# Optimization experiments

Measured on AMD Instinct MI355X. Metric: run time of the kernel, lower is better.

The kernel has to match this reference:

```python
import math
import jax, jax.numpy as jnp
from jax import lax
import numpy as np

D_MODEL = 2048
BATCH = 2
SEQ = 8192
DEPTH = 4

GRID_W = 64
CTX_LEN = 256
Q_BLOCK = 128
ROPE_BASE = 10000.0
EPS = 1e-6
N_EVEN = (DEPTH + 1) // 2
N_ODD = DEPTH // 2

A_HEADS = 8
A_Q_LORA = 768
A_KV_LORA = 512
A_NOPE = 128
A_ROPE = 64
A_V = 128
A_QK = A_NOPE + A_ROPE

B_HEADS = 8
B_DIM = 64
B_V = 2 * B_DIM

AB_SIZES = (A_Q_LORA, A_KV_LORA, A_ROPE, B_HEADS * 2 * B_DIM, B_HEADS * 2 * B_DIM, B_HEADS * B_V)
AB_IN = sum(AB_SIZES)
AB_OUT = A_HEADS * A_V + B_HEADS * B_V

C_HEADS = 16
C_KV_HEADS = 4
C_GROUP = C_HEADS // C_KV_HEADS
C_DIM = 128
C_IN = (C_HEADS + 2 * C_KV_HEADS) * C_DIM
C_OUT = C_HEADS * C_DIM

P_HEADS = 8
N_KEYS = 128
N_EXPERTS = N_KEYS * N_KEYS
P_DQ = 256
P_TOPK = 16
P_CHUNK = 128


def rmsnorm(x, g):
    xf = x.astype(jnp.float32)
    y = xf * lax.rsqrt(jnp.mean(xf * xf, axis=-1, keepdims=True) + EPS)
    return (y * g.astype(jnp.float32)).astype(x.dtype)


def modulate(h, shift, scale):
    return h * (1 + scale) + shift


def axial_angles(rows, rot_dim):
    n_freq = rot_dim // 4
    freqs = ROPE_BASE ** (-jnp.arange(n_freq, dtype=jnp.float32) / n_freq)
    row = jnp.broadcast_to(jnp.arange(rows, dtype=jnp.float32)[:, None], (rows, GRID_W)).reshape(-1)
    col = jnp.broadcast_to(jnp.arange(GRID_W, dtype=jnp.float32)[None, :], (rows, GRID_W)).reshape(-1)
    return row[:, None] * freqs, col[:, None] * freqs


def rope_half(x, ang):
    half = x.shape[-1] // 2
    a = ang.reshape((ang.shape[0],) + (1,) * (x.ndim - 3) + (ang.shape[-1],))
    cos = jnp.cos(a).astype(x.dtype)
    sin = jnp.sin(a).astype(x.dtype)
    x1, x2 = x[..., :half], x[..., half:]
    return jnp.concatenate([x1 * cos - x2 * sin, x1 * sin + x2 * cos], axis=-1)


def axial_rope(x, ang):
    row_ang, col_ang = ang
    half = x.shape[-1] // 2
    return jnp.concatenate([rope_half(x[..., :half], row_ang), rope_half(x[..., half:], col_ang)], axis=-1)


def sweep_query_blocks(fn, q):
    b, s = q.shape[:2]
    nb = s // Q_BLOCK
    blocks = jnp.moveaxis(q.reshape((b, nb, Q_BLOCK) + q.shape[2:]), 1, 0)
    out = lax.map(fn, blocks)
    return jnp.moveaxis(out, 0, 1).reshape((b, s) + out.shape[3:])


def attend(q, k, v, scale):
    s = jnp.einsum('bqhgd,bkhd->bhgqk', q, k).astype(jnp.float32) * scale
    p = jax.nn.softmax(s, axis=-1).astype(v.dtype)
    return jnp.einsum('bhgqk,bkhd->bqhgd', p, v)


def diff_attend(q, k, v, lam, scale):
    s = jnp.einsum('bqhmd,bkhmd->bhmqk', q, k).astype(jnp.float32) * scale
    p = jax.nn.softmax(s, axis=-1)
    w = (p[:, :, 0] - lam * p[:, :, 1]).astype(v.dtype)
    return jnp.einsum('bhqk,bkhd->bqhd', w, v)


def mixer_ab(h, hz, w_in, g_cq, w_uq, g_ckv, w_ukv, g_qn_a, g_kn_a, lam_vec, g_qn_b, g_kn_b, g_sub,
             w_out, ang_a, ang_b, lam_init, ctx_out):
    split_at = [int(i) for i in np.cumsum(AB_SIZES)[:-1]]

    def project(u):
        bsz, n = u.shape[:2]
        c_q, c_kv, k_rope, bq, bk, bv = jnp.split(u @ w_in, split_at, axis=-1)
        qa = rmsnorm((rmsnorm(c_q, g_cq) @ w_uq).reshape(bsz, n, A_HEADS, A_QK), g_qn_a)
        kv = (rmsnorm(c_kv, g_ckv) @ w_ukv).reshape(bsz, n, A_HEADS, A_NOPE + A_V)
        k_rope = jnp.broadcast_to(k_rope[:, :, None, :], (bsz, n, A_HEADS, A_ROPE))
        ka = rmsnorm(jnp.concatenate([kv[..., :A_NOPE], k_rope], axis=-1), g_kn_a)
        va = kv[..., A_NOPE:]
        qb = rmsnorm(bq.reshape(bsz, n, B_HEADS, 2, B_DIM), g_qn_b)
        kb = rmsnorm(bk.reshape(bsz, n, B_HEADS, 2, B_DIM), g_kn_b)
        vb = bv.reshape(bsz, n, B_HEADS, B_V)
        return qa, ka, va, qb, kb, vb

    def rope_mla(t):
        return jnp.concatenate([t[..., :A_NOPE], axial_rope(t[..., A_NOPE:], ang_a)], axis=-1)

    qa, ka, va, qb, kb, vb = project(h)
    qaz, kaz, vaz, qbz, kbz, vbz = project(hz)
    qa, ka = rope_mla(qa), rope_mla(ka)
    qb, kb = axial_rope(qb, ang_b), axial_rope(kb, ang_b)
    ka_all = jnp.concatenate([ka, kaz], axis=1)
    va_all = jnp.concatenate([va, vaz], axis=1)
    kb_all = jnp.concatenate([kb, kbz], axis=1)
    vb_all = jnp.concatenate([vb, vbz], axis=1)
    lv = lam_vec.astype(jnp.float32)
    lam = jnp.exp(jnp.sum(lv[0] * lv[1])) - jnp.exp(jnp.sum(lv[2] * lv[3])) + lam_init
    sa = A_QK ** -0.5
    sb = B_DIM ** -0.5

    def merge(oa, ob):
        bsz, n = oa.shape[:2]
        ob = rmsnorm(ob, g_sub) * (1.0 - lam_init)
        return jnp.concatenate([oa.reshape(bsz, n, -1), ob.reshape(bsz, n, -1)], axis=-1) @ w_out

    oa = sweep_query_blocks(lambda q: attend(q[:, :, :, None], ka_all, va_all, sa)[:, :, :, 0], qa)
    ob = sweep_query_blocks(lambda q: diff_attend(q, kb_all, vb_all, lam, sb), qb)
    out_x = merge(oa, ob)
    out_z = None
    if ctx_out:
        out_z = merge(attend(qaz[:, :, :, None], kaz, vaz, sa)[:, :, :, 0],
                      diff_attend(qbz, kbz, vbz, lam, sb))
    return out_x, out_z


def mixer_c(h, hz, w_in, g_qn, g_kn, w_out, ang, ctx_out):
    def project(u):
        bsz, n = u.shape[:2]
        p = u @ w_in
        q = p[..., :C_HEADS * C_DIM].reshape(bsz, n, C_KV_HEADS, C_GROUP, C_DIM)
        k = p[..., C_HEADS * C_DIM:(C_HEADS + C_KV_HEADS) * C_DIM].reshape(bsz, n, C_KV_HEADS, C_DIM)
        v = p[..., (C_HEADS + C_KV_HEADS) * C_DIM:].reshape(bsz, n, C_KV_HEADS, C_DIM)
        return rmsnorm(q, g_qn), rmsnorm(k, g_kn), v

    q, k, v = project(h)
    qz, kz, vz = project(hz)
    q, k = axial_rope(q, ang), axial_rope(k, ang)
    k_all = jnp.concatenate([k, kz], axis=1)
    v_all = jnp.concatenate([v, vz], axis=1)
    scale = C_DIM ** -0.5
    bsz, n = h.shape[:2]
    o = sweep_query_blocks(lambda qb: attend(qb, k_all, v_all, scale), q)
    out_x = o.reshape(bsz, n, C_OUT) @ w_out
    out_z = None
    if ctx_out:
        out_z = attend(qz, kz, vz, scale).reshape(bsz, hz.shape[1], C_OUT) @ w_out
    return out_x, out_z


def peer(h, w_pq, sub_keys, expert_u, expert_v):
    bsz, n, d = h.shape
    tokens = h.reshape(-1, P_CHUNK, d)

    def chunk(hc):
        q = (hc @ w_pq).reshape(P_CHUNK, P_HEADS, 2, P_DQ // 2)
        s = jnp.einsum('chpd,hpnd->chpn', q, sub_keys).astype(jnp.float32)
        s_top, i_top = lax.top_k(s, P_TOPK)
        cand = (s_top[:, :, 0, :, None] + s_top[:, :, 1, None, :]).reshape(P_CHUNK, P_HEADS, P_TOPK * P_TOPK)
        cand_idx = (i_top[:, :, 0, :, None] * N_KEYS + i_top[:, :, 1, None, :]).reshape(P_CHUNK, P_HEADS, P_TOPK * P_TOPK)
        best, pos = lax.top_k(cand, P_TOPK)
        idx = jnp.take_along_axis(cand_idx, pos, axis=-1)
        g = jax.nn.softmax(best, axis=-1)
        u = jnp.take(expert_u, idx, axis=0)
        a = jnp.einsum('cd,chkd->chk', hc, u).astype(jnp.float32)
        w = (g * jax.nn.gelu(a)).astype(h.dtype)
        vsel = jnp.take(expert_v, idx, axis=0)
        return jnp.einsum('chk,chkd->cd', w, vsel)

    return lax.map(chunk, tokens).reshape(bsz, n, d)


def setup_inputs(seed: int = 0) -> dict:
    key = jax.random.key(seed)
    ks = iter(jax.random.split(key, 40))
    f32 = jnp.float32

    def nrm(shape, scale):
        return jax.random.normal(next(ks), shape, f32) * scale

    def gain(shape):
        return 1.0 + 0.02 * jax.random.normal(next(ks), shape, f32)

    D = D_MODEL
    return {
        "x": nrm((BATCH, SEQ, D), 1.0),
        "c": nrm((BATCH, D), 1.0),
        "ctx": nrm((BATCH, CTX_LEN, D), 1.0),
        "c_ctx": nrm((D,), 1.0),
        "w_mod": nrm((DEPTH, D, 6 * D), 0.5 * D ** -0.5),
        "b_mod": nrm((DEPTH, 6 * D), 0.02),
        "g_norm1": gain((DEPTH, D)),
        "g_norm2": gain((DEPTH, D)),
        "w_in_ab": nrm((N_EVEN, D, AB_IN), D ** -0.5),
        "g_cq": gain((N_EVEN, A_Q_LORA)),
        "w_uq": nrm((N_EVEN, A_Q_LORA, A_HEADS * A_QK), A_Q_LORA ** -0.5),
        "g_ckv": gain((N_EVEN, A_KV_LORA)),
        "w_ukv": nrm((N_EVEN, A_KV_LORA, A_HEADS * (A_NOPE + A_V)), A_KV_LORA ** -0.5),
        "g_qn_a": gain((N_EVEN, A_QK)),
        "g_kn_a": gain((N_EVEN, A_QK)),
        "lam_vec": nrm((N_EVEN, 4, B_DIM), 0.1),
        "g_qn_b": gain((N_EVEN, B_DIM)),
        "g_kn_b": gain((N_EVEN, B_DIM)),
        "g_sub_b": gain((N_EVEN, B_V)),
        "w_out_ab": nrm((N_EVEN, AB_OUT, D), AB_OUT ** -0.5),
        "w_in_c": nrm((N_ODD, D, C_IN), D ** -0.5),
        "g_qn_c": gain((N_ODD, C_DIM)),
        "g_kn_c": gain((N_ODD, C_DIM)),
        "w_out_c": nrm((N_ODD, C_OUT, D), C_OUT ** -0.5),
        "w_pq": nrm((DEPTH, D, P_HEADS * P_DQ), D ** -0.5),
        "sub_keys": nrm((DEPTH, P_HEADS, 2, N_KEYS, P_DQ // 2), (P_DQ // 2) ** -0.5),
        "expert_u": nrm((DEPTH, N_EXPERTS, D), D ** -0.5),
        "expert_v": nrm((DEPTH, N_EXPERTS, D), (P_HEADS * P_TOPK) ** -0.5),
    }


def reference(x, c, ctx, c_ctx, w_mod, b_mod, g_norm1, g_norm2, w_in_ab, g_cq, w_uq, g_ckv, w_ukv,
              g_qn_a, g_kn_a, lam_vec, g_qn_b, g_kn_b, g_sub_b, w_out_ab, w_in_c, g_qn_c, g_kn_c,
              w_out_c, w_pq, sub_keys, expert_u, expert_v):
    seq = x.shape[1]
    rows = seq // GRID_W
    ang_a = axial_angles(rows, A_ROPE)
    ang_b = axial_angles(rows, B_DIM)
    ang_c = axial_angles(rows, C_DIM)
    z = ctx
    sc = jax.nn.silu(c)
    sz = jax.nn.silu(c_ctx)
    for layer in range(DEPTH):
        last = layer == DEPTH - 1
        e = layer // 2
        mod_x = (sc @ w_mod[layer] + b_mod[layer])[:, None, :]
        mod_z = sz @ w_mod[layer] + b_mod[layer]
        sh1, sc1, gt1, sh2, sc2, gt2 = jnp.split(mod_x, 6, axis=-1)
        zsh1, zsc1, zgt1, zsh2, zsc2, zgt2 = jnp.split(mod_z, 6, axis=-1)

        h = modulate(rmsnorm(x, g_norm1[layer]), sh1, sc1)
        hz = modulate(rmsnorm(z, g_norm1[layer]), zsh1, zsc1)
        if layer % 2 == 0:
            lam_init = 0.8 - 0.6 * math.exp(-0.3 * layer)
            out_x, out_z = mixer_ab(h, hz, w_in_ab[e], g_cq[e], w_uq[e], g_ckv[e], w_ukv[e],
                                    g_qn_a[e], g_kn_a[e], lam_vec[e], g_qn_b[e], g_kn_b[e],
                                    g_sub_b[e], w_out_ab[e], ang_a, ang_b, lam_init, not last)
        else:
            out_x, out_z = mixer_c(h, hz, w_in_c[e], g_qn_c[e], g_kn_c[e], w_out_c[e], ang_c, not last)
        x = x + gt1 * out_x
        x = x + gt2 * peer(modulate(rmsnorm(x, g_norm2[layer]), sh2, sc2),
                           w_pq[layer], sub_keys[layer], expert_u[layer], expert_v[layer])
        if not last:
            z = z + zgt1 * out_z
            z = z + zgt2 * peer(modulate(rmsnorm(z, g_norm2[layer]), zsh2, zsc2),
                                w_pq[layer], sub_keys[layer], expert_u[layer], expert_v[layer])
    return x
```

## Files before the change

kernel.hip:

```cpp
#include <hip/hip_runtime.h>
#include <stdint.h>
#include <stdio.h>

#ifndef MK_PER_PHASE_LAUNCH
#define MK_PER_PHASE_LAUNCH 0
#endif

#ifndef MLA_QL
#define MLA_QL 0
#endif
#ifndef GQA_QL
#define GQA_QL 0
#endif
#ifndef QKT_GRP
#define QKT_GRP 12
#endif
#ifndef MLA_SD
#define MLA_SD 1
#endif
#ifndef GQA_SD
#define GQA_SD 2
#endif
#ifndef ATT_SEL
#define ATT_SEL 3
#endif
#ifndef PH_DOUBLE
#define PH_DOUBLE 0u
#endif
#ifndef PH_MASK
#define PH_MASK 0xFFFFFFFFu
#endif
#define LAS __attribute__((address_space(3)))
typedef unsigned short bf16_t;
typedef short bf16x8 __attribute__((ext_vector_type(8)));
typedef short s16x4 __attribute__((ext_vector_type(4)));
typedef float f32x4 __attribute__((ext_vector_type(4)));
typedef float f32x2 __attribute__((ext_vector_type(2)));
typedef float f32x16 __attribute__((ext_vector_type(16)));
typedef unsigned u32x4 __attribute__((ext_vector_type(4)));
typedef unsigned u32x2 __attribute__((ext_vector_type(2)));
typedef __bf16 bf16x2_t __attribute__((ext_vector_type(2)));

constexpr int DM = 2048, NB = 2, SEQ = 8192, DEPTH = 4, CTXL = 256;
constexpr int TL = NB * SEQ;
constexpr int TZ = NB * CTXL;
constexpr int TT = TL + TZ;
constexpr int KPB = SEQ + CTXL;
constexpr int AB_IN = 4416, AB_INP = 4608;
constexpr int C_IN = 3072;
constexpr int NEXP = 16384;
constexpr float EPS = 1e-6f;
constexpr float LOG2E = 1.4426950408889634f;

constexpr size_t al256(size_t x) { return (x + 255) / 256 * 256; }
constexpr size_t WS_CTL = 0, CTL_BYTES = 1u << 20;
constexpr size_t WS_MOD = WS_CTL + CTL_BYTES;
constexpr size_t WS_TAB16 = WS_MOD + al256((size_t)4 * 3 * 12288 * 4);
constexpr size_t WS_TAB32 = WS_TAB16 + al256((size_t)128 * 16 * 2 * 4);
constexpr size_t WS_LAM = WS_TAB32 + al256((size_t)128 * 32 * 2 * 4);
constexpr size_t WS_WINAB = WS_LAM + 256;
constexpr size_t WS_WUQ = WS_WINAB + (size_t)2 * AB_INP * DM * 2;
constexpr size_t WS_WUKV = WS_WUQ + (size_t)2 * 1536 * 768 * 2;
constexpr size_t WS_WOUTAB = WS_WUKV + (size_t)2 * 2048 * 512 * 2;
constexpr size_t WS_WINC = WS_WOUTAB + (size_t)2 * DM * DM * 2;
constexpr size_t WS_WOUTC = WS_WINC + (size_t)2 * C_IN * DM * 2;
constexpr size_t WS_WPQ = WS_WOUTC + (size_t)2 * DM * DM * 2;
constexpr size_t WS_SUBK = WS_WPQ + (size_t)4 * DM * DM * 2;
constexpr size_t WS_EU = WS_SUBK + (size_t)4 * 8 * 2 * 128 * 128 * 2;
constexpr size_t WS_EV = WS_EU + (size_t)4 * NEXP * DM;
constexpr size_t WS_SU = WS_EV + (size_t)4 * NEXP * DM;
constexpr size_t WS_SV = WS_SU + (size_t)4 * NEXP * 4;
constexpr size_t WS_X = WS_SV + (size_t)4 * NEXP * 4;
constexpr size_t WS_H = WS_X + (size_t)TT * DM * 4;
constexpr size_t WS_P1 = WS_H + (size_t)TT * DM * 2;
constexpr size_t WS_QA = WS_P1 + (size_t)TT * AB_INP * 2;
constexpr size_t WS_KV = WS_QA + (size_t)TT * 1536 * 2;
constexpr size_t WS_Q1 = WS_KV + (size_t)TT * 2048 * 2;
constexpr size_t WS_K1 = WS_Q1 + (size_t)TT * 2048 * 2;
constexpr size_t WS_V1 = WS_K1 + (size_t)TT * 1536 * 2;
constexpr size_t WS_Q2 = WS_V1 + (size_t)TT * 1024 * 2;
constexpr size_t WS_K2 = WS_Q2 + (size_t)TT * 1024 * 2;
constexpr size_t WS_V2 = WS_K2 + (size_t)TT * 1024 * 2;
constexpr size_t WS_OF = WS_V2 + (size_t)TT * 1024 * 2;
constexpr size_t WS_AO = WS_OF + (size_t)TT * 3072 * 4;
constexpr size_t WS_PQ = WS_AO + (size_t)TT * DM * 2;
constexpr size_t WS_PIDX = WS_PQ + (size_t)TT * DM * 2;
constexpr size_t WS_PG = WS_PIDX + (size_t)TT * 128 * 4;
constexpr size_t WS_END = WS_PG + (size_t)TT * 128 * 4;

constexpr int LDS_MAIN = 157696;
constexpr int LDS_MISC = LDS_MAIN;
constexpr int LDS_BYTES = LDS_MAIN + 4096;

__device__ __forceinline__ unsigned cvt_pk_bf16(float lo, float hi) { unsigned r; asm("v_cvt_pk_bf16_f32 %0, %1, %2" : "=v"(r) : "v"(lo), "v"(hi)); return r; }
__device__ __forceinline__ float bf_lo(unsigned w) { return __uint_as_float(w << 16); }
__device__ __forceinline__ float bf_hi(unsigned w) { return __uint_as_float(w & 0xffff0000u); }
template <int M> __device__ __forceinline__ float swz_xor(float v) { return __int_as_float(__builtin_amdgcn_ds_swizzle(__float_as_int(v), (M << 10) | 0x1f)); }
__device__ __forceinline__ float xor32_partner(float v, int lane) {
    const auto rr = __builtin_amdgcn_permlane32_swap(__float_as_uint(v), __float_as_uint(v), false, false);
    return __uint_as_float(lane < 32 ? rr[1] : rr[0]);
}
// ... 472 lines not shown
typedef const __attribute__((address_space(4))) Params CParams;
struct Ctx {
    int tid, lane, wid, G, vcu, bx;
    unsigned char* ws; char* lds;
};

__device__ __forceinline__ void tconv(const Ctx& F, const float* src, bf16_t* dst, const float* gain, int nmat, int K, int N, int Npad) {
    float* tile = (float*)(F.lds + 32768);
    const int ntn = Npad / 64, ntk = K / 64, per = ntn * ntk, total = per * nmat;
    for (int it = F.vcu; it < total; it += F.G) {
        const int mat = it / per, rem = it % per, tn = rem / ntk, tk = rem % ntk, k0 = tk * 64, n0 = tn * 64;
        const float* s = src + (size_t)mat * K * N; bf16_t* d = dst + (size_t)mat * Npad * K;
        __syncthreads();
        { const int r = F.tid >> 4, c4 = (F.tid & 15) * 4;
#pragma unroll
          for (int i = 0; i < 2; ++i) { const int rr = r + i * 32; f32x4 v = (f32x4){0.f, 0.f, 0.f, 0.f};
              if (n0 + c4 < N) v = *(const f32x4*)(s + (size_t)(k0 + rr) * N + n0 + c4);
              tile[rr * 65 + c4 + 0] = v[0]; tile[rr * 65 + c4 + 1] = v[1]; tile[rr * 65 + c4 + 2] = v[2]; tile[rr * 65 + c4 + 3] = v[3]; } }
        __syncthreads();
        { const int n = F.tid >> 3, kc = (F.tid & 7) * 8; float v[8];
#pragma unroll
          for (int e = 0; e < 8; ++e) { v[e] = tile[(kc + e) * 65 + n]; if (gain) v[e] *= gain[(size_t)mat * K + k0 + kc + e]; }
          u32x4 w; w.x = cvt_pk_bf16(v[0], v[1]); w.y = cvt_pk_bf16(v[2], v[3]); w.z = cvt_pk_bf16(v[4], v[5]); w.w = cvt_pk_bf16(v[6], v[7]);
          *(u32x4*)(d + (size_t)(n0 + n) * K + k0 + kc) = w; }
    }
}
__device__ __forceinline__ void cvt_flat(const Ctx& F, const float* src, bf16_t* dst, size_t n8) {
    for (size_t i = (size_t)F.vcu * 512 + F.tid; i < n8; i += (size_t)F.G * 512) {
        const f32x4 a = *(const f32x4*)(src + i * 8), b = *(const f32x4*)(src + i * 8 + 4);
        u32x4 w; w.x = cvt_pk_bf16(a[0], a[1]); w.y = cvt_pk_bf16(a[2], a[3]); w.z = cvt_pk_bf16(b[0], b[1]); w.w = cvt_pk_bf16(b[2], b[3]);
        *(u32x4*)(dst + i * 8) = w;
    }
}
__device__ __forceinline__ void cvt_rows_fp8(const Ctx& F, const float* src, unsigned char* dst, float* descale, int R) {
    for (int row = F.vcu * 8 + F.wid; row < R; row += F.G * 8) {
        const float* s = src + (size_t)row * DM; f32x4 v[8]; float am = 0.f;
#pragma unroll
        for (int j = 0; j < 2; ++j)
#pragma unroll
            for (int i = 0; i < 4; ++i) { v[j * 4 + i] = *(const f32x4*)(s + j * 1024 + F.lane * 16 + i * 4);
#pragma unroll
                for (int e = 0; e < 4; ++e) am = fmaxf(am, fabsf(v[j * 4 + i][e])); }
        am = wave_max(am);
        const float sc = am > 0.f ? 384.f / am : 1.f;
#pragma unroll
        for (int j = 0; j < 2; ++j) { u32x4 w;
#pragma unroll
            for (int i = 0; i < 4; ++i) { const f32x4 x = v[j * 4 + i] * sc; unsigned p = __builtin_amdgcn_cvt_pk_fp8_f32(x[0], x[1], 0u, false); p = __builtin_amdgcn_cvt_pk_fp8_f32(x[2], x[3], p, true); w[i] = p; }
            *(u32x4*)(dst + (size_t)row * DM + j * 1024 + F.lane * 16) = w; }
        if (F.lane == 0) descale[row] = am > 0.f ? am * (1.f / 384.f) : 1.f;
    }
}
__device__ __forceinline__ float silu_f(float v) { return v / (1.f + __expf(-v)); }

__device__ __forceinline__ void prologue_phase(const Ctx& F, CParams& P) {
    unsigned char* ws = F.ws;
    {
        float* sv = (float*)F.lds;
        float* part = (float*)(F.lds + 24576);
        for (int i = F.tid; i < 3 * DM; i += 512) { const int v = i / DM, k = i % DM; const float cv = v < 2 ? P.c[v * DM + k] : P.c_ctx[k]; sv[i] = silu_f(cv); }
        __syncthreads();
        float* mod = (float*)(ws + WS_MOD);
        for (int it = F.vcu; it < DEPTH * 192; it += F.G) {
            const int l = it / 192, n0 = (it % 192) * 64;
            const float* wp = P.w_mod + ((size_t)l * DM + F.wid * 256) * 12288 + n0 + F.lane;
            float a0 = 0.f, a1 = 0.f, a2 = 0.f;
#pragma unroll 8
            for (int k = 0; k < 256; ++k) { const float w = wp[(size_t)k * 12288]; const int kk = F.wid * 256 + k; a0 += sv[kk] * w; a1 += sv[DM + kk] * w; a2 += sv[2 * DM + kk] * w; }
            part[(F.wid * 3 + 0) * 64 + F.lane] = a0; part[(F.wid * 3 + 1) * 64 + F.lane] = a1; part[(F.wid * 3 + 2) * 64 + F.lane] = a2;
            __syncthreads();
            if (F.wid < 3) { float s = 0.f;
#pragma unroll
                for (int w = 0; w < 8; ++w) s += part[(w * 3 + F.wid) * 64 + F.lane];
                mod[((size_t)l * 3 + F.wid) * 12288 + n0 + F.lane] = s + P.b_mod[(size_t)l * 12288 + n0 + F.lane]; }
            __syncthreads();
        }
    }
    if (F.vcu == 0) {
        float* t16 = (float*)(ws + WS_TAB16); float* t32 = (float*)(ws + WS_TAB32);
        for (int i = F.tid; i < 128 * 16; i += 512) { const int pos = i >> 4, f = i & 15; const float fr = powf(10000.f, -(float)f / 16.f); const float a = (float)pos * fr; float s, c; sincosf(a, &s, &c); t16[i * 2] = c; t16[i * 2 + 1] = s; }
        for (int i = F.tid; i < 128 * 32; i += 512) { const int pos = i >> 5, f = i & 31; const float fr = powf(10000.f, -(float)f / 32.f); const float a = (float)pos * fr; float s, c; sincosf(a, &s, &c); t32[i * 2] = c; t32[i * 2 + 1] = s; }
        if (F.wid < 2) { const float* lv = P.lam_vec + F.wid * 256; const float d1 = wave_sum(lv[F.lane] * lv[64 + F.lane]), d2 = wave_sum(lv[128 + F.lane] * lv[192 + F.lane]);
            const float lam_init = 0.8f - 0.6f * expf(-0.3f * (float)(2 * F.wid));
            if (F.lane == 0) ((float*)(ws + WS_LAM))[F.wid] = expf(d1) - expf(d2) + lam_init; }
    }
    tconv(F, P.w_in_ab, (bf16_t*)(ws + WS_WINAB), nullptr, 2, DM, AB_IN, AB_INP);
    tconv(F, P.w_uq, (bf16_t*)(ws + WS_WUQ), P.g_cq, 2, 768, 1536, 1536);
    tconv(F, P.w_ukv, (bf16_t*)(ws + WS_WUKV), P.g_ckv, 2, 512, 2048, 2048);
    tconv(F, P.w_out_ab, (bf16_t*)(ws + WS_WOUTAB), nullptr, 2, DM, DM, DM);
    tconv(F, P.w_in_c, (bf16_t*)(ws + WS_WINC), nullptr, 2, DM, C_IN, C_IN);
    tconv(F, P.w_out_c, (bf16_t*)(ws + WS_WOUTC), nullptr, 2, DM, DM, DM);
    tconv(F, P.w_pq, (bf16_t*)(ws + WS_WPQ), nullptr, 4, DM, DM, DM);
    cvt_flat(F, P.sub_keys, (bf16_t*)(ws + WS_SUBK), (size_t)4 * 8 * 2 * 128 * 128 / 8);
    cvt_rows_fp8(F, P.expert_u, ws + WS_EU, (float*)(ws + WS_SU), 4 * NEXP);
    cvt_rows_fp8(F, P.expert_v, ws + WS_EV, (float*)(ws + WS_SV), 4 * NEXP);
}

__device__ __forceinline__ void norm_phase(const Ctx& F, CParams& P, int layer, int which  , int m_rows) {
    float* X = (float*)(F.ws + WS_X); bf16_t* H = (bf16_t*)(F.ws + WS_H);
    const float* mod = (const float*)(F.ws + WS_MOD) + (size_t)layer * 3 * 12288;
    const float* gn = (which ? P.g_norm2 : P.g_norm1) + (size_t)layer * DM;
    const bool from_in = (layer == 0 && which == 0);
    for (int t = F.vcu * 8 + F.wid; t < m_rows; t += F.G * 8) {
        const int vs = vsel_of_row(t);
        const float* src = from_in ? (t < TL ? P.x + (size_t)t * DM : P.ctx + (size_t)(t - TL) * DM) : X + (size_t)t * DM;
        const float* shf = mod + (size_t)vs * 12288 + (which ? 3 : 0) * DM; const float* scl = shf + DM;
        f32x4 v[8]; float ss = 0.f;
#pragma unroll
        for (int j = 0; j < 8; ++j) { v[j] = *(const f32x4*)(src + j * 256 + F.lane * 4); ss += v[j][0] * v[j][0] + v[j][1] * v[j][1] + v[j][2] * v[j][2] + v[j][3] * v[j][3]; }
        ss = wave_sum(ss);
        const float rstd = rsqrtf(ss * (1.f / DM) + EPS);
#pragma unroll
        for (int j = 0; j < 8; ++j) { const int c = j * 256 + F.lane * 4;
            if (from_in) *(f32x4*)(X + (size_t)t * DM + c) = v[j];
            const f32x4 g = *(const f32x4*)(gn + c), sc = *(const f32x4*)(scl + c), sh = *(const f32x4*)(shf + c);
            f32x4 y;
#pragma unroll
            for (int e = 0; e < 4; ++e) y[e] = (v[j][e] * rstd * g[e]) * (1.f + sc[e]) + sh[e];
            u32x2 w; w.x = cvt_pk_bf16(y[0], y[1]); w.y = cvt_pk_bf16(y[2], y[3]);
            *(u32x2*)(H + (size_t)t * DM + c) = w; }
    }
}

__device__ __forceinline__ float grp16_sum(float v) { v += swz_xor<8>(v); v += swz_xor<4>(v); v += swz_xor<2>(v); v += swz_xor<1>(v); return v; }
__device__ __forceinline__ void rope4(float (&x)[4], int q16, int row, int col, const float* t16) {
    const int seg = q16 >> 3, f0 = (q16 & 3) * 4, pos = seg ? col : row; const bool first = (q16 & 7) < 4;
    const f32x4 c0 = *(const f32x4*)(t16 + (pos * 16 + f0) * 2), c1 = *(const f32x4*)(t16 + (pos * 16 + f0) * 2 + 4);
    const float cs[4] = {c0[0], c0[2], c1[0], c1[2]}, sn[4] = {c0[1], c0[3], c1[1], c1[3]};
// ... 202 lines not shown
        const int tile = u >> 3, h = u & 7, t0 = tile * 64;
        unsigned Ka[16], Kb[16];
        scan_set(Ka, PQ + (size_t)t0 * DM + h * 256, SK + (size_t)(h * 2) * 128 * 128, buf, lane);
        scan_set(Kb, PQ + (size_t)t0 * DM + h * 256 + 128, SK + (size_t)(h * 2 + 1) * 128 * 128, buf, lane);
        wave_lds_fence();
        float la[16], lb[16];
#pragma unroll
        for (int p = 0; p < 16; ++p) { la[p] = funkey(Ka[p] & ~127u); lb[p] = funkey(Kb[p] & ~127u);
            buf[lane * 33 + p] = __int_as_float(127 - (int)(Ka[p] & 127u)); buf[lane * 33 + 16 + p] = __int_as_float(127 - (int)(Kb[p] & 127u)); }
        wave_lds_fence();
        unsigned Kc[16];
#pragma unroll
        for (int p = 0; p < 16; ++p) Kc[p] = 0u;
#pragma unroll
        for (int r1 = 0; r1 < 16; ++r1)
#pragma unroll
            for (int r2 = 0; r2 < 16; ++r2) if ((r1 + 1) * (r2 + 1) <= 16) kins16(Kc, (fkey(la[r1] + lb[r2]) & ~255u) | (unsigned)(255 - (16 * r1 + r2)));
        float bv[16], sm = 0.f; unsigned idx[16];
#pragma unroll
        for (int p = 0; p < 16; ++p) { const int code = 255 - (int)(Kc[p] & 255u); bv[p] = funkey(Kc[p] & ~255u);
            idx[p] = (unsigned)(__float_as_int(buf[lane * 33 + (code >> 4)]) * 128 + __float_as_int(buf[lane * 33 + 16 + (code & 15)])); }
        const float bmax = bv[0];
#pragma unroll
        for (int p = 0; p < 16; ++p) { bv[p] = __expf(bv[p] - bmax); sm += bv[p]; }
        const float inv = 1.f / sm;
        const size_t o = ((size_t)(t0 + lane) * 8 + h) * 16;
#pragma unroll
        for (int q = 0; q < 4; ++q) { *(f32x4*)(PG + o + q * 4) = (f32x4){bv[q * 4] * inv, bv[q * 4 + 1] * inv, bv[q * 4 + 2] * inv, bv[q * 4 + 3] * inv};
            *(u32x4*)(PIDX + o + q * 4) = (u32x4){idx[q * 4], idx[q * 4 + 1], idx[q * 4 + 2], idx[q * 4 + 3]}; }
    }
}

__device__ __forceinline__ float gelu_tanh(float a) { const float u = 0.7978845608028654f * (a + 0.044715f * a * a * a); const float t = 1.f - 2.f / (1.f + __expf(2.f * u)); return 0.5f * a * (1.f + t); }
struct Row8 { u32x4 r[2]; };
__device__ __forceinline__ void ld_row8(Row8& R, const unsigned char* tab, int e, int lane) {
    const u32x4* rp = (const u32x4*)(tab + (size_t)e * DM);
    R.r[0] = rp[lane]; R.r[1] = rp[64 + lane];
}
__device__ __forceinline__ float dot_row8(const Row8& R, const float (&h)[32]) {
    float s0 = 0.f, s1 = 0.f, s2 = 0.f, s3 = 0.f;
#pragma unroll
    for (int j = 0; j < 2; ++j)
#pragma unroll
        for (int q = 0; q < 4; ++q) { const unsigned w = R.r[j][q]; const f32x2 lo = __builtin_amdgcn_cvt_pk_f32_fp8(w, false), hi = __builtin_amdgcn_cvt_pk_f32_fp8(w, true);
            s0 = fmaf(lo[0], h[j * 16 + q * 4 + 0], s0); s1 = fmaf(lo[1], h[j * 16 + q * 4 + 1], s1); s2 = fmaf(hi[0], h[j * 16 + q * 4 + 2], s2); s3 = fmaf(hi[1], h[j * 16 + q * 4 + 3], s3); }
    return (s0 + s1) + (s2 + s3);
}
__device__ __forceinline__ void fma_row8(float (&out)[32], const Row8& R, float w) {
#pragma unroll
    for (int j = 0; j < 2; ++j)
#pragma unroll
        for (int q = 0; q < 4; ++q) { const unsigned x = R.r[j][q]; const f32x2 lo = __builtin_amdgcn_cvt_pk_f32_fp8(x, false), hi = __builtin_amdgcn_cvt_pk_f32_fp8(x, true);
            out[j * 16 + q * 4 + 0] = fmaf(w, lo[0], out[j * 16 + q * 4 + 0]); out[j * 16 + q * 4 + 1] = fmaf(w, lo[1], out[j * 16 + q * 4 + 1]);
            out[j * 16 + q * 4 + 2] = fmaf(w, hi[0], out[j * 16 + q * 4 + 2]); out[j * 16 + q * 4 + 3] = fmaf(w, hi[1], out[j * 16 + q * 4 + 3]); }
}
__device__ __forceinline__ float reduce4(float s0, float s1, float s2, float s3, int lane) {
    const bool hi = (lane & 32) != 0, b4 = (lane & 16) != 0;
    const float r0 = xor32_partner(hi ? s0 : s2, lane), r1 = xor32_partner(hi ? s1 : s3, lane);
    const float a0 = (hi ? s2 : s0) + r0, a1 = (hi ? s3 : s1) + r1;
    const float r = swz_xor<16>(b4 ? a0 : a1);
    float b = (b4 ? a1 : a0) + r;
    b += swz_xor<8>(b); b += swz_xor<4>(b); b += swz_xor<2>(b); b += swz_xor<1>(b);
    return b;
}
__device__ __forceinline__ float rl_f(float v, int l) { return __uint_as_float(__builtin_amdgcn_readlane(__float_as_uint(v), l)); }
__device__ __forceinline__ void peer_expert_phase(const Ctx& F, CParams& P, int layer, int m_rows, bool last, bool dry) {
    const unsigned char* EU = F.ws + WS_EU + (size_t)layer * NEXP * DM; const unsigned char* EV = F.ws + WS_EV + (size_t)layer * NEXP * DM;
    const float* SU = (const float*)(F.ws + WS_SU) + (size_t)layer * NEXP; const float* SV = (const float*)(F.ws + WS_SV) + (size_t)layer * NEXP;
    const bf16_t* H = (const bf16_t*)(F.ws + WS_H); float* X = (float*)(F.ws + WS_X);
    const int* PIDX = (const int*)(F.ws + WS_PIDX); const float* PG = (const float*)(F.ws + WS_PG);
    const float* mod = (const float*)(F.ws + WS_MOD) + (size_t)layer * 3 * 12288;
    const int lane = F.lane;
    for (int t = F.vcu * 8 + F.wid; t < m_rows; t += F.G * 8) {
        float hf[32];
#pragma unroll
        for (int j = 0; j < 2; ++j) { const u32x4* hp = (const u32x4*)(H + (size_t)t * DM + j * 1024 + lane * 16); const u32x4 w0 = hp[0], w1 = hp[1];
#pragma unroll
            for (int q = 0; q < 4; ++q) { hf[j * 16 + q * 2] = bf_lo(w0[q]); hf[j * 16 + q * 2 + 1] = bf_hi(w0[q]); hf[j * 16 + 8 + q * 2] = bf_lo(w1[q]); hf[j * 16 + 8 + q * 2 + 1] = bf_hi(w1[q]); } }
        int id[2]; float wv[2];
        id[0] = PIDX[(size_t)t * 128 + lane]; id[1] = PIDX[(size_t)t * 128 + 64 + lane];
#pragma unroll
        for (int half = 0; half < 2; ++half) {
            const int idr = id[half]; float acc = 0.f;
            const float gk = PG[(size_t)t * 128 + half * 64 + lane], su = SU[idr], sv = SV[idr];
            Row8 A[4], B[4];
#pragma unroll
            for (int q = 0; q < 4; ++q) ld_row8(A[q], EU, __builtin_amdgcn_readlane(idr, q), lane);
#pragma unroll 1
            for (int k = 0; k < 64; k += 8) {
#pragma unroll
                for (int q = 0; q < 4; ++q) ld_row8(B[q], EU, __builtin_amdgcn_readlane(idr, k + 4 + q), lane);
                { const float b = reduce4(dot_row8(A[0], hf), dot_row8(A[1], hf), dot_row8(A[2], hf), dot_row8(A[3], hf), lane);
#pragma unroll
                  for (int q = 0; q < 4; ++q) { const float tq = rl_f(b, 16 * q); acc = (lane == k + q) ? tq : acc; } }
                if (k + 8 < 64) {
#pragma unroll
                    for (int q = 0; q < 4; ++q) ld_row8(A[q], EU, __builtin_amdgcn_readlane(idr, k + 8 + q), lane); }
                { const float b = reduce4(dot_row8(B[0], hf), dot_row8(B[1], hf), dot_row8(B[2], hf), dot_row8(B[3], hf), lane);
#pragma unroll
                  for (int q = 0; q < 4; ++q) { const float tq = rl_f(b, 16 * q); acc = (lane == k + 4 + q) ? tq : acc; } }
            }
            wv[half] = gk * gelu_tanh(acc * su) * sv;
        }
        float out[32];
#pragma unroll
        for (int i = 0; i < 32; ++i) out[i] = 0.f;
#pragma unroll
        for (int half = 0; half < 2; ++half) {
            const int idr = id[half]; const float wr = wv[half];
            Row8 A[4], B[4];
#pragma unroll
            for (int q = 0; q < 4; ++q) ld_row8(A[q], EV, __builtin_amdgcn_readlane(idr, q), lane);
#pragma unroll 1
            for (int k = 0; k < 64; k += 8) {
#pragma unroll
                for (int q = 0; q < 4; ++q) ld_row8(B[q], EV, __builtin_amdgcn_readlane(idr, k + 4 + q), lane);
#pragma unroll
                for (int q = 0; q < 4; ++q) fma_row8(out, A[q], rl_f(wr, k + q));
                if (k + 8 < 64) {
#pragma unroll
                    for (int q = 0; q < 4; ++q) ld_row8(A[q], EV, __builtin_amdgcn_readlane(idr, k + 8 + q), lane); }
#pragma unroll
                for (int q = 0; q < 4; ++q) fma_row8(out, B[q], rl_f(wr, k + 4 + q));
            }
        }
        const int vs = vsel_of_row(t);
        const float* gate = mod + (size_t)vs * 12288 + 5 * DM;
        float* xr = X + (size_t)t * DM; float* dst = dry ? (float*)(F.ws + WS_OF) + (size_t)t * DM : (last ? P.out + (size_t)t * DM : xr);
        float ssq = 0.f;
#pragma unroll
        for (int j = 0; j < 2; ++j)
#pragma unroll
            for (int q = 0; q < 4; ++q) { const int c = j * 1024 + lane * 16 + q * 4; const f32x4 xo = *(const f32x4*)(xr + c), g = *(const f32x4*)(gate + c);
                f32x4 y; y[0] = xo[0] + g[0] * out[j * 16 + q * 4 + 0]; y[1] = xo[1] + g[1] * out[j * 16 + q * 4 + 1]; y[2] = xo[2] + g[2] * out[j * 16 + q * 4 + 2]; y[3] = xo[3] + g[3] * out[j * 16 + q * 4 + 3];
                *(f32x4*)(dst + c) = y;
                out[j * 16 + q * 4 + 0] = y[0]; out[j * 16 + q * 4 + 1] = y[1]; out[j * 16 + q * 4 + 2] = y[2]; out[j * 16 + q * 4 + 3] = y[3];
                ssq += y[0] * y[0] + y[1] * y[1] + y[2] * y[2] + y[3] * y[3]; }
        if (!last && !dry) {
            const float rstd = rsqrtf(wave_sum(ssq) * (1.f / DM) + EPS);
            const float* gn = P.g_norm1 + (size_t)(layer + 1) * DM;
            const float* shf = mod + (size_t)3 * 12288 + (size_t)vs * 12288; const float* scl = shf + DM;
            bf16_t* hrow = (bf16_t*)(F.ws + WS_H) + (size_t)t * DM;
#pragma unroll
            for (int j = 0; j < 2; ++j) { u32x4 w[2];
#pragma unroll
                for (int q = 0; q < 4; ++q) { const int c = j * 1024 + lane * 16 + q * 4; const f32x4 g = *(const f32x4*)(gn + c), sc = *(const f32x4*)(scl + c), sh = *(const f32x4*)(shf + c);
                    float y[4];
#pragma unroll
                    for (int e2 = 0; e2 < 4; ++e2) y[e2] = (out[j * 16 + q * 4 + e2] * rstd * g[e2]) * (1.f + sc[e2]) + sh[e2];
                    w[q >> 1][(q & 1) * 2] = cvt_pk_bf16(y[0], y[1]); w[q >> 1][(q & 1) * 2 + 1] = cvt_pk_bf16(y[2], y[3]); }
                *(u32x4*)(hrow + j * 1024 + lane * 16) = w[0]; *(u32x4*)(hrow + j * 1024 + lane * 16 + 8) = w[1]; }
        }
    }
}

constexpr int N_PHASES = 1 + 2 * 11 + 2 * 9 - 3;
__global__ void __launch_bounds__(512, 2) mk_fwd(Params Pval) {
    extern __shared__ __attribute__((aligned(16))) unsigned char lds_raw[];
    LAS unsigned char* ldsl = (LAS unsigned char*)lds_raw;
    volatile LAS unsigned* misc = (volatile LAS unsigned*)(ldsl + LDS_MISC);
    if (threadIdx.x < 16) misc[threadIdx.x] = 0u;
    __syncthreads();
    XcdBarrier bar = xcd_barrier_post((unsigned*)(Pval.ws + WS_CTL) + 1024, misc);
    const int wid0 = __builtin_amdgcn_readfirstlane((int)threadIdx.x >> 6);
    const int lo = Pval.ph_lo, hi = Pval.ph_hi; int ph = 0;
#define MKCTX() Ctx F; { const int lane_ = fresh_lane(); int wid_ = wid0; asm volatile("" : "+s"(wid_)); const int tid_ = wid_ * 64 + lane_; F.tid = tid_; F.lane = lane_; F.wid = wid_; \
        int G_ = gridDim.x, bx_ = blockIdx.x; asm volatile("" : "+s"(G_), "+s"(bx_)); F.G = G_; F.vcu = (G_ % 8 == 0) ? (bx_ % 8) * (G_ / 8) + bx_ / 8 : bx_; F.bx = bx_; } \
        unsigned long long kp_ = (unsigned long long)__builtin_amdgcn_kernarg_segment_ptr(); asm volatile("" : "+s"(kp_)); CParams& P = *(CParams*)kp_; \
        F.ws = P.ws; F.lds = (char*)lds_raw; unsigned char* ws = F.ws; (void)ws; \
        bf16_t* Hb = (bf16_t*)(ws + WS_H); bf16_t* P1 = (bf16_t*)(ws + WS_P1); float* X = (float*)(ws + WS_X); const float* mod = (const float*)(ws + WS_MOD); (void)Hb; (void)P1; (void)X; (void)mod;
#define PHASE(cls, ...) do { if (ph >= lo && ph < hi) { if constexpr ((PH_MASK >> (cls)) & 1u) { \
        if constexpr ((PH_DOUBLE >> (cls)) & 1u) { const bool dry = true; (void)dry; MKCTX(); __VA_ARGS__; __syncthreads(); } \
        { const bool dry = false; (void)dry; MKCTX(); __VA_ARGS__; } } if (ph + 1 < hi) { int w0_ = wid0; asm volatile("" : "+s"(w0_)); xcd_barrier(bar, w0_ == 0 && fresh_lane() == 0); } } ++ph; } while (0)

    PHASE(0, prologue_phase(F, P));
#pragma unroll 1
    for (int layer = 0; layer < DEPTH; ++layer) {
        const int e = layer >> 1; const bool even = (layer & 1) == 0, lastl = layer == DEPTH - 1;
        const int m_post = lastl ? TL : TT;
        if (layer == 0) PHASE(1, norm_phase(F, P, layer, 0, TT));
        PHASE(2, { const bf16_t* W = even ? (const bf16_t*)(ws + WS_WINAB) + (size_t)e * AB_INP * DM : (const bf16_t*)(ws + WS_WINC) + (size_t)e * C_IN * DM;
                const int N = even ? AB_INP : C_IN;
                pg8::Gemm g{Hb, W, TT, N, DM, DM}; pg8::StaticOrder S; S.init(TT, N, F.G, F.bx);
                pg8::EpiBf16 E{P1, N};
// ... 57 lines not shown
```

Baseline: 14.35 ms.

## Store PEER expert tables in FP6 with hardware pack/unpack instead of FP8

Expert U/V rows are quantized to FP6 (24 bytes per lane-row instead of 32) using the gfx950 scaled FP6 pack/unpack instructions. An LDS permutation table reorders values to match the hardware packing. The token-row layout switches to contiguous 32 elements per lane, and the expert loop gains a configurable batch size. This cuts expert-gather memory traffic by a quarter, which should help a bandwidth-bound gather, at the cost of lower numeric precision in the FFN weights and extra LDS staging during prologue conversion.

```diff
diff --git a/kernel.hip b/kernel.hip
--- a/kernel.hip
+++ b/kernel.hip
@@ -14,6 +14,9 @@
 #endif
 #ifndef QKT_GRP
 #define QKT_GRP 12
+#endif
+#ifndef EB
+#define EB 4
 #endif
 #ifndef MLA_SD
 #define MLA_SD 1
@@ -67,6 +70,7 @@
 constexpr size_t WS_WPQ = WS_WOUTC + (size_t)2 * DM * DM * 2;
 constexpr size_t WS_SUBK = WS_WPQ + (size_t)4 * DM * DM * 2;
 constexpr size_t WS_EU = WS_SUBK + (size_t)4 * 8 * 2 * 128 * 128 * 2;
+constexpr int EROW = DM * 6 / 8;
 constexpr size_t WS_EV = WS_EU + (size_t)4 * NEXP * DM;
 constexpr size_t WS_SU = WS_EV + (size_t)4 * NEXP * DM;
 constexpr size_t WS_SV = WS_SU + (size_t)4 * NEXP * 4;
@@ -605,23 +609,51 @@
         *(u32x4*)(dst + i * 8) = w;
     }
 }
-__device__ __forceinline__ void cvt_rows_fp8(const Ctx& F, const float* src, unsigned char* dst, float* descale, int R) {
+typedef unsigned v6u __attribute__((ext_vector_type(6)));
+typedef float v32f __attribute__((ext_vector_type(32)));
+typedef float v16f __attribute__((ext_vector_type(16)));
+__device__ __forceinline__ float fp6_val(int c) { return c < 8 ? c * 0.125f : (c < 16 ? 1.f + (c - 8) * 0.125f : (c < 24 ? 2.f + (c - 16) * 0.25f : 4.f + (c - 24) * 0.5f)); }
+__device__ __forceinline__ int fp6_code(float x) { return x < 1.f ? (int)(x * 8.f + 0.5f) : (x < 2.f ? 8 + (int)((x - 1.f) * 8.f + 0.5f) : (x < 4.f ? 16 + (int)((x - 2.f) * 4.f + 0.5f) : 24 + (int)((x - 4.f) * 2.f + 0.5f))); }
+__device__ __forceinline__ void cvt_rows_fp6(const Ctx& F, const float* src, unsigned char* dst, float* descale, int R) {
+    float* stg = (float*)(F.lds + 65536) + F.wid * (64 * 33);
+    int* permL = (int*)(F.lds + 65536 + 8 * 64 * 33 * 4) + F.wid * 32;
+    float fac;
+    {   v16f lo, hi;
+#pragma unroll
+        for (int i = 0; i < 16; ++i) { lo[i] = fp6_val(i); hi[i] = fp6_val(16 + i); }
+        const v6u w = __builtin_amdgcn_cvt_scalef32_2xpk16_fp6_f32(lo, hi, 1.0f);
+        const v32f f = __builtin_amdgcn_cvt_scalef32_pk32_f32_fp6(w, 1.0f);
+        float mx = 0.f;
+#pragma unroll
+        for (int j = 0; j < 32; ++j) mx = fmaxf(mx, f[j]);
+        fac = mx * (1.f / 7.5f);
+        const float inv = fac > 0.f ? 1.f / fac : 1.f;
+        if (F.lane == 0) {
+#pragma unroll
+            for (int j = 0; j < 32; ++j) permL[j] = fp6_code(f[j] * inv) & 31; }
+        asm volatile("s_waitcnt lgkmcnt(0)" ::: "memory"); __builtin_amdgcn_wave_barrier(); asm volatile("" ::: "memory");
+    }
     for (int row = F.vcu * 8 + F.wid; row < R; row += F.G * 8) {
-        const float* s = src + (size_t)row * DM; f32x4 v[8]; float am = 0.f;
-#pragma unroll
-        for (int j = 0; j < 2; ++j)
-#pragma unroll
-            for (int i = 0; i < 4; ++i) { v[j * 4 + i] = *(const f32x4*)(s + j * 1024 + F.lane * 16 + i * 4);
-#pragma unroll
-                for (int e = 0; e < 4; ++e) am = fmaxf(am, fabsf(v[j * 4 + i][e])); }
+        const float* s = src + (size_t)row * DM + F.lane * 32; f32x4 v[8]; float am = 0.f;
+#pragma unroll
+        for (int i = 0; i < 8; ++i) { v[i] = *(const f32x4*)(s + i * 4);
+#pragma unroll
+            for (int e = 0; e < 4; ++e) am = fmaxf(am, fabsf(v[i][e])); }
         am = wave_max(am);
-        const float sc = am > 0.f ? 384.f / am : 1.f;
-#pragma unroll
-        for (int j = 0; j < 2; ++j) { u32x4 w;
-#pragma unroll
-            for (int i = 0; i < 4; ++i) { const f32x4 x = v[j * 4 + i] * sc; unsigned p = __builtin_amdgcn_cvt_pk_fp8_f32(x[0], x[1], 0u, false); p = __builtin_amdgcn_cvt_pk_fp8_f32(x[2], x[3], p, true); w[i] = p; }
-            *(u32x4*)(dst + (size_t)row * DM + j * 1024 + F.lane * 16) = w; }
-        if (F.lane == 0) descale[row] = am > 0.f ? am * (1.f / 384.f) : 1.f;
+        const float sc = am > 0.f ? 7.f / am : 1.f;
+#pragma unroll
+        for (int i = 0; i < 8; ++i)
+#pragma unroll
+            for (int e = 0; e < 4; ++e) stg[F.lane * 33 + permL[i * 4 + e]] = v[i][e] * sc;
+        asm volatile("s_waitcnt lgkmcnt(0)" ::: "memory"); __builtin_amdgcn_wave_barrier(); asm volatile("" ::: "memory");
+        v16f lo, hi;
+#pragma unroll
+        for (int i = 0; i < 16; ++i) { lo[i] = stg[F.lane * 33 + i]; hi[i] = stg[F.lane * 33 + 16 + i]; }
+        asm volatile("s_waitcnt lgkmcnt(0)" ::: "memory"); __builtin_amdgcn_wave_barrier(); asm volatile("" ::: "memory");
+        const v6u w = __builtin_amdgcn_cvt_scalef32_2xpk16_fp6_f32(lo, hi, 1.0f);
+        u32x2* d = (u32x2*)(dst + (size_t)row * EROW + F.lane * 24);
+        d[0] = (u32x2){w[0], w[1]}; d[1] = (u32x2){w[2], w[3]}; d[2] = (u32x2){w[4], w[5]};
+        if (F.lane == 0) descale[row] = (am > 0.f ? am * (1.f / 7.f) : 1.f) / (fac > 0.f ? fac : 1.f);
     }
 }
 __device__ __forceinline__ float silu_f(float v) { return v / (1.f + __expf(-v)); }
@@ -665,8 +697,8 @@
     tconv(F, P.w_out_c, (bf16_t*)(ws + WS_WOUTC), nullptr, 2, DM, DM, DM);
     tconv(F, P.w_pq, (bf16_t*)(ws + WS_WPQ), nullptr, 4, DM, DM, DM);
     cvt_flat(F, P.sub_keys, (bf16_t*)(ws + WS_SUBK), (size_t)4 * 8 * 2 * 128 * 128 / 8);
-    cvt_rows_fp8(F, P.expert_u, ws + WS_EU, (float*)(ws + WS_SU), 4 * NEXP);
-    cvt_rows_fp8(F, P.expert_v, ws + WS_EV, (float*)(ws + WS_SV), 4 * NEXP);
+    cvt_rows_fp6(F, P.expert_u, ws + WS_EU, (float*)(ws + WS_SU), 4 * NEXP);
+    cvt_rows_fp6(F, P.expert_v, ws + WS_EV, (float*)(ws + WS_SV), 4 * NEXP);
 }
 
 __device__ __forceinline__ void norm_phase(const Ctx& F, CParams& P, int layer, int which  , int m_rows) {
@@ -935,27 +967,26 @@
 }
 
 __device__ __forceinline__ float gelu_tanh(float a) { const float u = 0.7978845608028654f * (a + 0.044715f * a * a * a); const float t = 1.f - 2.f / (1.f + __expf(2.f * u)); return 0.5f * a * (1.f + t); }
-struct Row8 { u32x4 r[2]; };
-__device__ __forceinline__ void ld_row8(Row8& R, const unsigned char* tab, int e, int lane) {
-    const u32x4* rp = (const u32x4*)(tab + (size_t)e * DM);
-    R.r[0] = rp[lane]; R.r[1] = rp[64 + lane];
-}
-__device__ __forceinline__ float dot_row8(const Row8& R, const float (&h)[32]) {
+struct Row6 { u32x2 r[3]; };
+__device__ __forceinline__ void ld_row6(Row6& R, const unsigned char* tab, int e, int lane) {
+    const u32x2* rp = (const u32x2*)(tab + (size_t)e * EROW + (unsigned)lane * 24u);
+    R.r[0] = rp[0]; R.r[1] = rp[1]; R.r[2] = rp[2];
+}
+__device__ __forceinline__ v32f dq_row6(const Row6& R) { const v6u w = {R.r[0].x, R.r[0].y, R.r[1].x, R.r[1].y, R.r[2].x, R.r[2].y}; return __builtin_amdgcn_cvt_scalef32_pk32_f32_fp6(w, 1.0f); }
+__device__ __forceinline__ float dot_row6(const Row6& R, const float (&h)[32]) {
+    const v32f f = dq_row6(R);
     float s0 = 0.f, s1 = 0.f, s2 = 0.f, s3 = 0.f;
 #pragma unroll
-    for (int j = 0; j < 2; ++j)
-#pragma unroll
-        for (int q = 0; q < 4; ++q) { const unsigned w = R.r[j][q]; const f32x2 lo = __builtin_amdgcn_cvt_pk_f32_fp8(w, false), hi = __builtin_amdgcn_cvt_pk_f32_fp8(w, true);
-            s0 = fmaf(lo[0], h[j * 16 + q * 4 + 0], s0); s1 = fmaf(lo[1], h[j * 16 + q * 4 + 1], s1); s2 = fmaf(hi[0], h[j * 16 + q * 4 + 2], s2); s3 = fmaf(hi[1], h[j * 16 + q * 4 + 3], s3); }
-    return (s0 + s1) + (s2 + s3);
-}
-__device__ __forceinline__ void fma_row8(float (&out)[32], const Row8& R, float w) {
-#pragma unroll
-    for (int j = 0; j < 2; ++j)
-#pragma unroll
-        for (int q = 0; q < 4; ++q) { const unsigned x = R.r[j][q]; const f32x2 lo = __builtin_amdgcn_cvt_pk_f32_fp8(x, false), hi = __builtin_amdgcn_cvt_pk_f32_fp8(x, true);
-            out[j * 16 + q * 4 + 0] = fmaf(w, lo[0], out[j * 16 + q * 4 + 0]); out[j * 16 + q * 4 + 1] = fmaf(w, lo[1], out[j * 16 + q * 4 + 1]);
-            out[j * 16 + q * 4 + 2] = fmaf(w, hi[0], out[j * 16 + q * 4 + 2]); out[j * 16 + q * 4 + 3] = fmaf(w, hi[1], out[j * 16 + q * 4 + 3]); }
+    for (int i = 0; i < 8; ++i) { s0 = fmaf(f[i * 4 + 0], h[i * 4 + 0], s0); s1 = fmaf(f[i * 4 + 1], h[i * 4 + 1], s1); s2 = fmaf(f[i * 4 + 2], h[i * 4 + 2], s2); s3 = fmaf(f[i * 4 + 3], h[i * 4 + 3], s3); }
+    const float s = (s0 + s1) + (s2 + s3);
+    __builtin_amdgcn_sched_barrier(0);
+    return s;
+}
+__device__ __forceinline__ void fma_row6(float (&out)[32], const Row6& R, float w) {
+    const v32f f = dq_row6(R);
+#pragma unroll
+    for (int i = 0; i < 32; ++i) out[i] = fmaf(w, f[i], out[i]);
+    __builtin_amdgcn_sched_barrier(0);
 }
 __device__ __forceinline__ float reduce4(float s0, float s1, float s2, float s3, int lane) {
     const bool hi = (lane & 32) != 0, b4 = (lane & 16) != 0;
@@ -967,8 +998,9 @@
     return b;
 }
 __device__ __forceinline__ float rl_f(float v, int l) { return __uint_as_float(__builtin_amdgcn_readlane(__float_as_uint(v), l)); }
+__device__ __forceinline__ void wr_lane(float& dst, float val_uniform, int lane_uniform, int lane) { asm volatile("" : "+s"(lane_uniform)); dst = (lane == lane_uniform) ? val_uniform : dst; }
 __device__ __forceinline__ void peer_expert_phase(const Ctx& F, CParams& P, int layer, int m_rows, bool last, bool dry) {
-    const unsigned char* EU = F.ws + WS_EU + (size_t)layer * NEXP * DM; const unsigned char* EV = F.ws + WS_EV + (size_t)layer * NEXP * DM;
+    const unsigned char* EU = F.ws + WS_EU + (size_t)layer * NEXP * EROW; const unsigned char* EV = F.ws + WS_EV + (size_t)layer * NEXP * EROW;
     const float* SU = (const float*)(F.ws + WS_SU) + (size_t)layer * NEXP; const float* SV = (const float*)(F.ws + WS_SV) + (size_t)layer * NEXP;
     const bf16_t* H = (const bf16_t*)(F.ws + WS_H); float* X = (float*)(F.ws + WS_X);
     const int* PIDX = (const int*)(F.ws + WS_PIDX); const float* PG = (const float*)(F.ws + WS_PG);
@@ -976,32 +1008,35 @@
     const int lane = F.lane;
     for (int t = F.vcu * 8 + F.wid; t < m_rows; t += F.G * 8) {
         float hf[32];
-#pragma unroll
-        for (int j = 0; j < 2; ++j) { const u32x4* hp = (const u32x4*)(H + (size_t)t * DM + j * 1024 + lane * 16); const u32x4 w0 = hp[0], w1 = hp[1];
-#pragma unroll
-            for (int q = 0; q < 4; ++q) { hf[j * 16 + q * 2] = bf_lo(w0[q]); hf[j * 16 + q * 2 + 1] = bf_hi(w0[q]); hf[j * 16 + 8 + q * 2] = bf_lo(w1[q]); hf[j * 16 + 8 + q * 2 + 1] = bf_hi(w1[q]); } }
+        { const u32x4* hp = (const u32x4*)(H + (size_t)t * DM + (unsigned)lane * 32u);
+#pragma unroll
+          for (int j = 0; j < 4; ++j) { const u32x4 w = hp[j];
+#pragma unroll
+              for (int q = 0; q < 4; ++q) { hf[j * 8 + q * 2] = bf_lo(w[q]); hf[j * 8 + q * 2 + 1] = bf_hi(w[q]); } } }
         int id[2]; float wv[2];
         id[0] = PIDX[(size_t)t * 128 + lane]; id[1] = PIDX[(size_t)t * 128 + 64 + lane];
 #pragma unroll
         for (int half = 0; half < 2; ++half) {
             const int idr = id[half]; float acc = 0.f;
             const float gk = PG[(size_t)t * 128 + half * 64 + lane], su = SU[idr], sv = SV[idr];
-            Row8 A[4], B[4];
-#pragma unroll
-            for (int q = 0; q < 4; ++q) ld_row8(A[q], EU, __builtin_amdgcn_readlane(idr, q), lane);
+            Row6 A[EB], B[EB];
+#pragma unroll
+            for (int q = 0; q < EB; ++q) ld_row6(A[q], EU, __builtin_amdgcn_readlane(idr, q), lane);
 #pragma unroll 1
-            for (int k = 0; k < 64; k += 8) {
-#pragma unroll
-                for (int q = 0; q < 4; ++q) ld_row8(B[q], EU, __builtin_amdgcn_readlane(idr, k + 4 + q), lane);
-                { const float b = reduce4(dot_row8(A[0], hf), dot_row8(A[1], hf), dot_row8(A[2], hf), dot_row8(A[3], hf), lane);
-#pragma unroll
-                  for (int q = 0; q < 4; ++q) { const float tq = rl_f(b, 16 * q); acc = (lane == k + q) ? tq : acc; } }
-                if (k + 8 < 64) {
-#pragma unroll
-                    for (int q = 0; q < 4; ++q) ld_row8(A[q], EU, __builtin_amdgcn_readlane(idr, k + 8 + q), lane); }
-                { const float b = reduce4(dot_row8(B[0], hf), dot_row8(B[1], hf), dot_row8(B[2], hf), dot_row8(B[3], hf), lane);
-#pragma unroll
-                  for (int q = 0; q < 4; ++q) { const float tq = rl_f(b, 16 * q); acc = (lane == k + 4 + q) ? tq : acc; } }
+            for (int k = 0; k < 64; k += 2 * EB) {
+#pragma unroll
+                for (int q = 0; q < EB; ++q) ld_row6(B[q], EU, __builtin_amdgcn_readlane(idr, k + EB + q), lane);
+#pragma unroll
+                for (int g = 0; g < EB; g += 4) { const float b = reduce4(dot_row6(A[g], hf), dot_row6(A[g + 1], hf), dot_row6(A[g + 2], hf), dot_row6(A[g + 3], hf), lane);
+#pragma unroll
+                    for (int q = 0; q < 4; ++q) wr_lane(acc, rl_f(b, 16 * q), k + g + q, lane); }
+                if (k + 2 * EB < 64) {
+#pragma unroll
+                    for (int q = 0; q < EB; ++q) ld_row6(A[q], EU, __builtin_amdgcn_readlane(idr, k + 2 * EB + q), lane); }
+#pragma unroll
+                for (int g = 0; g < EB; g += 4) { const float b = reduce4(dot_row6(B[g], hf), dot_row6(B[g + 1], hf), dot_row6(B[g + 2], hf), dot_row6(B[g + 3], hf), lane);
+#pragma unroll
+                    for (int q = 0; q < 4; ++q) wr_lane(acc, rl_f(b, 16 * q), k + EB + g + q, lane); }
             }
             wv[half] = gk * gelu_tanh(acc * su) * sv;
         }
@@ -1011,48 +1046,47 @@
 #pragma unroll
         for (int half = 0; half < 2; ++half) {
             const int idr = id[half]; const float wr = wv[half];
-            Row8 A[4], B[4];
-#pragma unroll
-            for (int q = 0; q < 4; ++q) ld_row8(A[q], EV, __builtin_amdgcn_readlane(idr, q), lane);
+            Row6 A[EB], B[EB];
+#pragma unroll
+            for (int q = 0; q < EB; ++q) ld_row6(A[q], EV, __builtin_amdgcn_readlane(idr, q), lane);
 #pragma unroll 1
-            for (int k = 0; k < 64; k += 8) {
-#pragma unroll
-                for (int q = 0; q < 4; ++q) ld_row8(B[q], EV, __builtin_amdgcn_readlane(idr, k + 4 + q), lane);
-#pragma unroll
-                for (int q = 0; q < 4; ++q) fma_row8(out, A[q], rl_f(wr, k + q));
-                if (k + 8 < 64) {
-#pragma unroll
-                    for (int q = 0; q < 4; ++q) ld_row8(A[q], EV, __builtin_amdgcn_readlane(idr, k + 8 + q), lane); }
-#pragma unroll
-                for (int q = 0; q < 4; ++q) fma_row8(out, B[q], rl_f(wr, k + 4 + q));
+            for (int k = 0; k < 64; k += 2 * EB) {
+#pragma unroll
+                for (int q = 0; q < EB; ++q) ld_row6(B[q], EV, __builtin_amdgcn_readlane(idr, k + EB + q), lane);
+#pragma unroll
+                for (int q = 0; q < EB; ++q) fma_row6(out, A[q], rl_f(wr, k + q));
+                if (k + 2 * EB < 64) {
+#pragma unroll
+                    for (int q = 0; q < EB; ++q) ld_row6(A[q], EV, __builtin_amdgcn_readlane(idr, k + 2 * EB + q), lane); }
+#pragma unroll
+                for (int q = 0; q < EB; ++q) fma_row6(out, B[q], rl_f(wr, k + EB + q));
             }
         }
         const int vs = vsel_of_row(t);
         const float* gate = mod + (size_t)vs * 12288 + 5 * DM;
         float* xr = X + (size_t)t * DM; float* dst = dry ? (float*)(F.ws + WS_OF) + (size_t)t * DM : (last ? P.out + (size_t)t * DM : xr);
         float ssq = 0.f;
-#pragma unroll
-        for (int j = 0; j < 2; ++j)
-#pragma unroll
-            for (int q = 0; q < 4; ++q) { const int c = j * 1024 + lane * 16 + q * 4; const f32x4 xo = *(const f32x4*)(xr + c), g = *(const f32x4*)(gate + c);
-                f32x4 y; y[0] = xo[0] + g[0] * out[j * 16 + q * 4 + 0]; y[1] = xo[1] + g[1] * out[j * 16 + q * 4 + 1]; y[2] = xo[2] + g[2] * out[j * 16 + q * 4 + 2]; y[3] = xo[3] + g[3] * out[j * 16 + q * 4 + 3];
-                *(f32x4*)(dst + c) = y;
-                out[j * 16 + q * 4 + 0] = y[0]; out[j * 16 + q * 4 + 1] = y[1]; out[j * 16 + q * 4 + 2] = y[2]; out[j * 16 + q * 4 + 3] = y[3];
-                ssq += y[0] * y[0] + y[1] * y[1] + y[2] * y[2] + y[3] * y[3]; }
+        const unsigned lo32 = (unsigned)lane * 32u;
+#pragma unroll
+        for (int q = 0; q < 8; ++q) { const unsigned c = lo32 + q * 4; const f32x4 xo = *(const f32x4*)(xr + c), g = *(const f32x4*)(gate + c);
+            f32x4 y; y[0] = xo[0] + g[0] * out[q * 4 + 0]; y[1] = xo[1] + g[1] * out[q * 4 + 1]; y[2] = xo[2] + g[2] * out[q * 4 + 2]; y[3] = xo[3] + g[3] * out[q * 4 + 3];
+            *(f32x4*)(dst + c) = y;
+            out[q * 4 + 0] = y[0]; out[q * 4 + 1] = y[1]; out[q * 4 + 2] = y[2]; out[q * 4 + 3] = y[3];
+            ssq += y[0] * y[0] + y[1] * y[1] + y[2] * y[2] + y[3] * y[3]; }
         if (!last && !dry) {
             const float rstd = rsqrtf(wave_sum(ssq) * (1.f / DM) + EPS);
             const float* gn = P.g_norm1 + (size_t)(layer + 1) * DM;
             const float* shf = mod + (size_t)3 * 12288 + (size_t)vs * 12288; const float* scl = shf + DM;
             bf16_t* hrow = (bf16_t*)(F.ws + WS_H) + (size_t)t * DM;
 #pragma unroll
-            for (int j = 0; j < 2; ++j) { u32x4 w[2];
-#pragma unroll
-                for (int q = 0; q < 4; ++q) { const int c = j * 1024 + lane * 16 + q * 4; const f32x4 g = *(const f32x4*)(gn + c), sc = *(const f32x4*)(scl + c), sh = *(const f32x4*)(shf + c);
+            for (int j = 0; j < 4; ++j) { u32x4 w;
+#pragma unroll
+                for (int q = 0; q < 2; ++q) { const unsigned c = lo32 + j * 8 + q * 4; const f32x4 g = *(const f32x4*)(gn + c), sc = *(const f32x4*)(scl + c), sh = *(const f32x4*)(shf + c);
                     float y[4];
 #pragma unroll
-                    for (int e2 = 0; e2 < 4; ++e2) y[e2] = (out[j * 16 + q * 4 + e2] * rstd * g[e2]) * (1.f + sc[e2]) + sh[e2];
-                    w[q >> 1][(q & 1) * 2] = cvt_pk_bf16(y[0], y[1]); w[q >> 1][(q & 1) * 2 + 1] = cvt_pk_bf16(y[2], y[3]); }
-                *(u32x4*)(hrow + j * 1024 + lane * 16) = w[0]; *(u32x4*)(hrow + j * 1024 + lane * 16 + 8) = w[1]; }
+                    for (int e2 = 0; e2 < 4; ++e2) y[e2] = (out[j * 8 + q * 4 + e2] * rstd * g[e2]) * (1.f + sc[e2]) + sh[e2];
+                    w[q * 2] = cvt_pk_bf16(y[0], y[1]); w[q * 2 + 1] = cvt_pk_bf16(y[2], y[3]); }
+                *(u32x4*)(hrow + lo32 + j * 8) = w; }
         }
     }
 }
```

Result: faster. 13.56 ms (-5.5%).
